# Kernel tuning notes

Hardware: AMD Instinct MI355X
Metric: run time of the kernel (lower is better)

The kernel has to match this reference:

```python
"""One inference step (prompt group + sample group) of a 2-layer hybrid decoder trunk.

Each layer uses Hymba-style parallel head groups. A single combined input projection
w_in (D_MODEL -> PROJ_WIDTH) is partitioned column-wise as
[q | f | i | g | B | C | h]. The first four blocks (each HGRN_WIDTH wide) feed mixer A,
an HGRN2 gated linear recurrence with state expansion: 4 heads of head_dim 128, state
128x128 per head, with a layer-wise growing forget-gate lower bound. The last three
blocks (each CONV_WIDTH wide) feed mixer B, a short gated convolution
y = B * conv3(C * h) with a depthwise causal width-3 convolution. The two group outputs
are concatenated and passed through a single output projection w_out. A dense
squared-ReLU MLP follows. Both sublayers use DeepNorm post-normalisation:
x <- LayerNorm(alpha * x + sublayer(x)).

Inputs:
  x_prompt   (BATCH, SEQ, D_MODEL)             new sequences, positions 0..SEQ-1
  x_sample   (DEC_BATCH, DEC_SEQ, D_MODEL)     new tokens at positions PAST_LEN..PAST_LEN+DEC_SEQ-1
  state_hgrn (DEPTH, DEC_BATCH, HGRN_HEADS, HGRN_HEAD_DIM, HGRN_HEAD_DIM)  HGRN2 matrix states
  state_conv (DEPTH, DEC_BATCH, CONV_K-1, CONV_WIDTH)  last CONV_K-1 conv input rows (C*h)
  weights (stacked over DEPTH).
Returns the tuple:
  (y_prompt          (BATCH, SEQ, D_MODEL),
   y_sample          (DEC_BATCH, DEC_SEQ, D_MODEL),
   new_hgrn_prompt   (DEPTH, BATCH, HGRN_HEADS, HGRN_HEAD_DIM, HGRN_HEAD_DIM),
   new_conv_prompt   (DEPTH, BATCH, CONV_K-1, CONV_WIDTH),
   new_hgrn_sample   (DEPTH, DEC_BATCH, HGRN_HEADS, HGRN_HEAD_DIM, HGRN_HEAD_DIM),
   new_conv_sample   (DEPTH, DEC_BATCH, CONV_K-1, CONV_WIDTH))
"""
import math
import jax
import jax.numpy as jnp
from jax import lax

D_MODEL = 1024
BATCH = 8
SEQ = 2048
DEPTH = 2
DEC_BATCH = 128
DEC_SEQ = 8

MIX_WIDTH = D_MODEL
HGRN_WIDTH = MIX_WIDTH // 2
CONV_WIDTH = MIX_WIDTH - HGRN_WIDTH
HGRN_HEAD_DIM = 128
HGRN_HEADS = HGRN_WIDTH // HGRN_HEAD_DIM
CONV_K = 3
D_FF = 4 * D_MODEL
CHUNK = 64
PROJ_WIDTH = 4 * HGRN_WIDTH + 3 * CONV_WIDTH
SPLITS = (HGRN_WIDTH, 2 * HGRN_WIDTH, 3 * HGRN_WIDTH, 4 * HGRN_WIDTH,
          4 * HGRN_WIDTH + CONV_WIDTH, 4 * HGRN_WIDTH + 2 * CONV_WIDTH)
ALPHA = float((2 * DEPTH) ** 0.25)
BETA = float((8 * DEPTH) ** -0.25)
LN_EPS = 1e-5
RMS_EPS = 1e-6


def _layer_norm(x, g, b):
    xf = x.astype(jnp.float32)
    mu = jnp.mean(xf, axis=-1, keepdims=True)
    xc = xf - mu
    var = jnp.mean(xc * xc, axis=-1, keepdims=True)
    y = xc * lax.rsqrt(var + LN_EPS) * g.astype(jnp.float32) + b.astype(jnp.float32)
    return y.astype(x.dtype)


def _hgrn2(q, log_f, k, v, s0):
    """Per-token causal HGRN2 recurrence evaluated in chunks.
    S_t = diag(f_t) S_{t-1} + k_t outer v_t,  o_t = S_t^T q_t,  k_t = 1 - f_t.
    q, log_f, k: (B, T, H, DK); v: (B, T, H, DV); s0: (B, H, DK, DV); all float32."""
    bsz, t_len, n_h, d_k = q.shape
    d_v = v.shape[-1]
    c = math.gcd(t_len, CHUNK)
    n = t_len // c

    def to_chunks(a):
        return jnp.moveaxis(a.reshape(bsz, n, c, *a.shape[2:]), 1, 0)

    causal = jnp.tril(jnp.ones((c, c), dtype=bool))[None, :, :, None, None]

    def step(s_prev, inp):
        qc, lfc, kc, vc = inp
        b = jnp.cumsum(lfc, axis=1)
        o_inter = jnp.einsum('bthk,bhkv->bthv', qc * jnp.exp(b), s_prev)
        diff = b[:, :, None] - b[:, None, :]
        decay = jnp.exp(jnp.where(causal, diff, -jnp.inf))
        scores = jnp.einsum('bthk,btshk,bshk->bhts', qc, decay, kc)
        o_intra = jnp.einsum('bhts,bshv->bthv', scores, vc)
        b_last = b[:, -1]
        k_dec = kc * jnp.exp(b_last[:, None] - b)
        s_new = jnp.exp(b_last)[..., None] * s_prev + jnp.einsum('bshk,bshv->bhkv', k_dec, vc)
        return s_new, o_inter + o_intra

    s_fin, o = lax.scan(step, s0, (to_chunks(q), to_chunks(log_f), to_chunks(k), to_chunks(v)))
    o = jnp.moveaxis(o, 0, 1).reshape(bsz, t_len, n_h, d_v)
    return o, s_fin


def _layer(x, s_hgrn, conv_buf, lb, w_in, conv_w, onorm_g, w_out,
           ln1_g, ln1_b, w_ff1, w_ff2, ln2_g, ln2_b):
    bsz, t_len, _ = x.shape
    f32 = jnp.float32
    proj = jnp.einsum('btd,dp->btp', x, w_in)
    q, f_pre, i_val, g, gate_b, gate_c, h = jnp.split(proj, SPLITS, axis=-1)

    shp = (bsz, t_len, HGRN_HEADS, HGRN_HEAD_DIM)
    qh = jax.nn.silu(q.astype(f32)).reshape(shp)
    lbh = lb.reshape(HGRN_HEADS, HGRN_HEAD_DIM)
    log_f = jnp.logaddexp(jnp.log(lbh), jnp.log1p(-lbh) + jax.nn.log_sigmoid(f_pre.astype(f32).reshape(shp)))
    kh = -jnp.expm1(log_f)
    vh = i_val.astype(f32).reshape(shp)
    o, s_new = _hgrn2(qh, log_f, kh, vh, s_hgrn.astype(f32))
    o = o * lax.rsqrt(jnp.mean(o * o, axis=-1, keepdims=True) + RMS_EPS)
    o = o.reshape(bsz, t_len, HGRN_WIDTH) * onorm_g.astype(f32) * jax.nn.silu(g.astype(f32))

    u = gate_c * h
    full = jnp.concatenate([conv_buf.astype(u.dtype), u], axis=1)
    conv_out = sum(conv_w[j] * full[:, j:j + t_len] for j in range(CONV_K))
    yc = gate_b * conv_out
    new_buf = full[:, t_len:]

    mix = jnp.einsum('btm,md->btd', jnp.concatenate([o.astype(x.dtype), yc], axis=-1), w_out)
    x = _layer_norm(ALPHA * x + mix, ln1_g, ln1_b)

    hid = jnp.square(jax.nn.relu(jnp.einsum('btd,df->btf', x, w_ff1)))
    x = _layer_norm(ALPHA * x + jnp.einsum('btf,fd->btd', hid, w_ff2), ln2_g, ln2_b)
    return x, s_new, new_buf


def setup_inputs(seed: int = 0) -> dict:
    key = jax.random.key(seed)
    ks = jax.random.split(key, 16)
    nrm = jax.random.normal
    x_prompt = nrm(ks[0], (BATCH, SEQ, D_MODEL), jnp.float32)
    x_sample = nrm(ks[1], (DEC_BATCH, DEC_SEQ, D_MODEL), jnp.float32)
    state_hgrn = 0.5 * nrm(ks[2], (DEPTH, DEC_BATCH, HGRN_HEADS, HGRN_HEAD_DIM, HGRN_HEAD_DIM), jnp.float32)
    state_conv = 0.5 * nrm(ks[3], (DEPTH, DEC_BATCH, CONV_K - 1, CONV_WIDTH), jnp.float32)
    col_scale = jnp.concatenate([
        jnp.ones((2 * HGRN_WIDTH,), jnp.float32), jnp.full((HGRN_WIDTH,), BETA, jnp.float32),
        jnp.ones((HGRN_WIDTH + 2 * CONV_WIDTH,), jnp.float32), jnp.full((CONV_WIDTH,), BETA, jnp.float32)])
    w_in = nrm(ks[4], (DEPTH, D_MODEL, PROJ_WIDTH), jnp.float32) * (D_MODEL ** -0.5) * col_scale
    lb_logits = nrm(ks[5], (DEPTH, HGRN_WIDTH), jnp.float32)
    conv_w = nrm(ks[6], (DEPTH, CONV_K, CONV_WIDTH), jnp.float32) * (CONV_K ** -0.5)
    onorm_g = 1.0 + 0.01 * nrm(ks[7], (DEPTH, HGRN_WIDTH), jnp.float32)
    w_out = nrm(ks[8], (DEPTH, MIX_WIDTH, D_MODEL), jnp.float32) * (MIX_WIDTH ** -0.5) * BETA
    ln1_g = 1.0 + 0.01 * nrm(ks[9], (DEPTH, D_MODEL), jnp.float32)
    ln1_b = 0.01 * nrm(ks[10], (DEPTH, D_MODEL), jnp.float32)
    w_ff1 = nrm(ks[11], (DEPTH, D_MODEL, D_FF), jnp.float32) * (D_MODEL ** -0.5) * BETA
    w_ff2 = nrm(ks[12], (DEPTH, D_FF, D_MODEL), jnp.float32) * (D_FF ** -0.5) * BETA
    ln2_g = 1.0 + 0.01 * nrm(ks[13], (DEPTH, D_MODEL), jnp.float32)
    ln2_b = 0.01 * nrm(ks[14], (DEPTH, D_MODEL), jnp.float32)
    return {"x_prompt": x_prompt, "x_sample": x_sample,
            "state_hgrn": state_hgrn, "state_conv": state_conv,
            "w_in": w_in, "lb_logits": lb_logits, "conv_w": conv_w, "onorm_g": onorm_g,
            "w_out": w_out, "ln1_g": ln1_g, "ln1_b": ln1_b,
            "w_ff1": w_ff1, "w_ff2": w_ff2, "ln2_g": ln2_g, "ln2_b": ln2_b}


def reference(x_prompt, x_sample, state_hgrn, state_conv, w_in, lb_logits, conv_w, onorm_g,
              w_out, ln1_g, ln1_b, w_ff1, w_ff2, ln2_g, ln2_b):
    p = jax.nn.softmax(lb_logits.astype(jnp.float32), axis=0)
    cum = jnp.cumsum(p, axis=0)
    lower_bounds = cum - cum[0:1]

    yp, ys = x_prompt, x_sample
    hp_list, cp_list, hs_list, cs_list = [], [], [], []
    for l in range(DEPTH):
        weights = (w_in[l], conv_w[l], onorm_g[l], w_out[l], ln1_g[l], ln1_b[l],
                   w_ff1[l], w_ff2[l], ln2_g[l], ln2_b[l])
        s0 = jnp.zeros((BATCH, HGRN_HEADS, HGRN_HEAD_DIM, HGRN_HEAD_DIM), jnp.float32)
        b0 = jnp.zeros((BATCH, CONV_K - 1, CONV_WIDTH), x_prompt.dtype)
        yp, hp, cp = _layer(yp, s0, b0, lower_bounds[l], *weights)
        ys, hs, cs = _layer(ys, state_hgrn[l], state_conv[l], lower_bounds[l], *weights)
        hp_list.append(hp.astype(x_prompt.dtype))
        cp_list.append(cp.astype(x_prompt.dtype))
        hs_list.append(hs.astype(state_hgrn.dtype))
        cs_list.append(cs.astype(state_conv.dtype))
    new_hgrn_prompt = jnp.stack(hp_list, axis=0)
    new_conv_prompt = jnp.stack(cp_list, axis=0)
    new_hgrn_sample = jnp.stack(hs_list, axis=0)
    new_conv_sample = jnp.stack(cs_list, axis=0)
    return (yp, ys, new_hgrn_prompt, new_conv_prompt, new_hgrn_sample, new_conv_sample)
```

## Files before the change

kernel.hip:

```cpp
#include <hip/hip_runtime.h>
#include <hip/hip_cooperative_groups.h>
#include <cstdio>
#include <cstdint>
namespace cg = cooperative_groups;
#define MK_N_LAUNCHES 1
#define REPMASK 0
namespace pg8 {
#define PG8_LAS __attribute__((address_space(3)))
typedef unsigned short bf16_t;
typedef short bf16x8 __attribute__((ext_vector_type(8)));
typedef float f32x4 __attribute__((ext_vector_type(4)));
typedef unsigned u32x4 __attribute__((ext_vector_type(4)));
constexpr int BM = 256, BK = 64, HALF = 128, HTB = HALF * BK * 2  , STAGE_BYTES = 8 * HTB, NXCD = 8, WGM = 8;

__host__ __device__ __forceinline__ int lds_byte(int r, int c) { const int st = (r >> 4) * 2 + (c >> 5), rr = r & 15, cc = c & 31, ob = rr * 64 + cc * 2; return st * 1024 + (ob ^ (((ob >> 9) & 1) << 5)); }
__host__ __device__ __forceinline__ void stage_rc(int b, int& R, int& C) { const int st = b / 1024, sb = b % 1024, swz = sb ^ (((sb >> 9) & 1) << 5); R = (st >> 1) * 16 + swz / 64; C = (st & 1) * 32 + (swz % 64) / 2; }
__host__ __device__ __forceinline__ int perm32(int rho) { const int n = rho >> 4, i = rho & 15; return 8 * (i >> 2) + 4 * n + (i & 3); }

struct Unit { int pm, pn; };
struct Gemm { const bf16_t* A; const bf16_t* Bt; int M, N, K; };

struct StaticOrder {
    int nM, nN, nwg, G, c;
    __host__ __device__ void init(int M, int N, int G_, int c_) { nM = M / BM; nN = N / BM; nwg = nM * nN; G = G_; c = c_; }
    __host__ __device__ bool next(int i, Unit& u) const {
        const long L = (long)i * G + c; if (L >= nwg) return false;
        int wgid = (int)L; { const int q = nwg / NXCD, r = nwg % NXCD, xcd = wgid % NXCD, off = wgid / NXCD; wgid = (xcd < r ? xcd * (q + 1) : r * (q + 1) + (xcd - r) * q) + off; }
        const int nig = WGM * nN, gid = wgid / nig, fm = gid * WGM, gsz = (nM - fm) < WGM ? (nM - fm) : WGM;
        u.pm = fm + ((wgid % nig) % gsz); u.pn = (wgid % nig) / gsz; return true;
    }
    __device__ __forceinline__ void a_ready(const Unit&) const {}
    __device__ __forceinline__ void done(const Unit&) const {}
};

__device__ __forceinline__ unsigned cvt_pk_bf16(float lo, float hi) { unsigned r; asm volatile("v_cvt_pk_bf16_f32 %0, %1, %2" : "=v"(r) : "v"(lo), "v"(hi)); return r; }
template <class Epi, class Sched, bool ALIGN_EPI = false, bool SP2 = false>
__device__ __forceinline__ void gemm_phase(PG8_LAS unsigned char* lds, const Gemm g, const Sched& S, const Epi& E) {
    int tid_ = threadIdx.x; asm volatile("" : "+v"(tid_));
    const int tid = tid_, wid = __builtin_amdgcn_readfirstlane(tid >> 6), lane = tid & 63, wr = wid >> 2, wc = wid & 3, fr = lane & 15, fq = lane >> 4;
    const int K = g.K, nt = K / BK;
    unsigned voffA[2], voffB[2];
#pragma unroll
    for (int i = 0; i < 2; ++i) { int R, C; stage_rc(tid * 16 + i * 8192, R, C); const int Rb = Epi::PERM ? ((R & ~31) + perm32(R & 31)) : R;
        voffA[i] = (unsigned)(R * K + C) * 2u; voffB[i] = (unsigned)(Rb * K + C) * 2u; }
    const size_t kstep = (size_t)(BK * 2);
    const size_t hstep = (size_t)HALF * K * 2;
    const size_t tstep = 2 * hstep;
    const unsigned ldsw = (unsigned)wid * 1024u;
    const int aoff = lds_byte(wr * 64 + fr, fq * 8), boff = lds_byte(wc * 32 + fr, fq * 8);
#define PG8_SA(b, h) (((b) * 2 + (h)) * HTB)
#define PG8_SB(b, h) ((4 + (b) * 2 + (h)) * HTB)
#define PG8_STAGE(bufoff, gbase, voff) do { _Pragma("unroll") for (int _i = 0; _i < 2; ++_i) \
        __builtin_amdgcn_global_load_lds((const unsigned*)((const char*)(gbase) + (voff)[_i]), (PG8_LAS unsigned*)(lds + (bufoff) + ldsw + _i * 8192), 16, 0, 0); } while (0)
#define PG8_LDA(dst, b, h) do { _Pragma("unroll") for (int m = 0; m < 4; ++m) _Pragma("unroll") for (int k = 0; k < 2; ++k) dst[m][k] = *(const PG8_LAS bf16x8*)(lds + PG8_SA(b, h) + aoff + m * 2048 + k * 1024); } while (0)
#define PG8_LDB(dst, b, h) do { _Pragma("unroll") for (int n = 0; n < 2; ++n) _Pragma("unroll") for (int k = 0; k < 2; ++k) dst[n][k] = *(const PG8_LAS bf16x8*)(lds + PG8_SB(b, h) + boff + n * 2048 + k * 1024); } while (0)
#define PG8_MMA(ai, bj, At, Bt) do { __builtin_amdgcn_s_setprio(1); _Pragma("unroll") for (int m = 0; m < 4; ++m) _Pragma("unroll") for (int n = 0; n < 2; ++n) _Pragma("unroll") for (int k = 0; k < 2; ++k) \
        acc[ai][bj][m][n] = __builtin_amdgcn_mfma_f32_16x16x32_bf16(Bt[n][k], At[m][k], acc[ai][bj][m][n], 0, 0, 0); __builtin_amdgcn_s_setprio(0); } while (0)
#define PG8_WAIT_V(n) asm volatile("s_waitcnt vmcnt(" #n ")" ::: "memory")
#define PG8_WAIT_L(n) asm volatile("s_waitcnt lgkmcnt(" #n ")" ::: "memory")
#define PG8_BAR __builtin_amdgcn_s_barrier()
#define PG8_SCHED __builtin_amdgcn_sched_barrier(0)
    Unit cur, nxt; int ui = 0;
    if (!S.next(0, cur)) return;
    f32x4 acc[2][2][4][2];
#pragma unroll
    for (int a = 0; a < 2; ++a)
#pragma unroll
        for (int b = 0; b < 2; ++b)
#pragma unroll
            for (int m = 0; m < 4; ++m)
#pragma unroll
                for (int n = 0; n < 2; ++n) acc[a][b][m][n] = (f32x4){0.f, 0.f, 0.f, 0.f};
    bf16x8 At[4][2], B0[2][2], B1[2][2];
    const char* cA = (const char*)g.A + (size_t)cur.pm * tstep; const char* cB = (const char*)g.Bt + (size_t)cur.pn * tstep;
    S.a_ready(cur);
    if constexpr (SP2) {
        PG8_STAGE(PG8_SB(0, 0), cB, voffB); PG8_STAGE(PG8_SB(0, 1), cB + hstep, voffB); PG8_STAGE(PG8_SA(0, 0), cA, voffA); PG8_STAGE(PG8_SA(0, 1), cA + hstep, voffA);
        if (wr == 1) PG8_BAR;
        PG8_WAIT_V(2); PG8_BAR;
        PG8_STAGE(PG8_SB(1, 0), cB + kstep, voffB); PG8_STAGE(PG8_SA(1, 0), cA + kstep, voffA); PG8_STAGE(PG8_SB(1, 1), cB + hstep + kstep, voffB);
        PG8_WAIT_V(6); PG8_BAR;
    } else {
        PG8_STAGE(PG8_SB(0, 0), cB, voffB); PG8_STAGE(PG8_SA(0, 0), cA, voffA); PG8_STAGE(PG8_SB(0, 1), cB + hstep, voffB); PG8_STAGE(PG8_SA(0, 1), cA + hstep, voffA);
        if (wr == 1) PG8_BAR;
        PG8_WAIT_V(4); PG8_BAR;
        PG8_STAGE(PG8_SB(1, 0), cB + kstep, voffB); PG8_STAGE(PG8_SA(1, 0), cA + kstep, voffA); PG8_STAGE(PG8_SB(1, 1), cB + hstep + kstep, voffB);
        PG8_WAIT_V(6); PG8_BAR;
    }
    for (;;) {
        const bool has_next = S.next(ui + 1, nxt);
        const char* nA = has_next ? (const char*)g.A + (size_t)nxt.pm * tstep : cA; const char* nB = has_next ? (const char*)g.Bt + (size_t)nxt.pn * tstep : cB;
        for (int t = 0; t < nt; t += 2) {
            const bool last = (t == nt - 2);
            const char* a1 = cA + (size_t)(t + 1) * kstep;
            const char* a2 = last ? nA : cA + (size_t)(t + 2) * kstep; const char* b2 = last ? nB : cB + (size_t)(t + 2) * kstep;
            const char* a3 = a2 + kstep; const char* b3 = b2 + kstep;
            if (last && has_next) S.a_ready(nxt);
            if constexpr (SP2) {
            PG8_LDB(B0, 0, 0); PG8_LDB(B1, 0, 1); PG8_SCHED; PG8_LDA(At, 0, 0); PG8_STAGE(PG8_SA(1, 1), a1 + hstep, voffA);
            PG8_WAIT_V(8); PG8_WAIT_L(0); PG8_BAR; PG8_MMA(0, 0, At, B0); PG8_MMA(0, 1, At, B1); PG8_BAR; PG8_SCHED;
            PG8_LDA(At, 0, 1); PG8_STAGE(PG8_SB(0, 0), b2, voffB); PG8_STAGE(PG8_SB(0, 1), b2 + hstep, voffB); PG8_STAGE(PG8_SA(0, 0), a2, voffA);
            PG8_WAIT_V(8); PG8_WAIT_L(0); PG8_BAR; PG8_MMA(1, 0, At, B0); PG8_MMA(1, 1, At, B1); PG8_BAR; PG8_SCHED;
            PG8_LDB(B0, 1, 0); PG8_LDB(B1, 1, 1); PG8_SCHED; PG8_LDA(At, 1, 0); PG8_STAGE(PG8_SA(0, 1), a2 + hstep, voffA);
            PG8_WAIT_V(8); PG8_WAIT_L(0); PG8_BAR; PG8_MMA(0, 0, At, B0); PG8_MMA(0, 1, At, B1); PG8_BAR; PG8_SCHED;
            PG8_LDA(At, 1, 1); PG8_STAGE(PG8_SB(1, 0), b3, voffB); PG8_STAGE(PG8_SB(1, 1), b3 + hstep, voffB); PG8_STAGE(PG8_SA(1, 0), a3, voffA);
            PG8_WAIT_V(8); PG8_WAIT_L(0); PG8_BAR; PG8_MMA(1, 0, At, B0); PG8_MMA(1, 1, At, B1); PG8_BAR; PG8_SCHED;
            } else {
            PG8_LDB(B0, 0, 0); PG8_SCHED; PG8_LDA(At, 0, 0); PG8_STAGE(PG8_SA(1, 1), a1 + hstep, voffA);
            PG8_WAIT_L(8); PG8_BAR; PG8_WAIT_L(0); PG8_MMA(0, 0, At, B0); PG8_BAR; PG8_SCHED;
            PG8_LDB(B1, 0, 1); PG8_STAGE(PG8_SB(0, 0), b2, voffB);
            PG8_BAR; PG8_WAIT_L(0); PG8_MMA(0, 1, At, B1); PG8_BAR;
            PG8_LDA(At, 0, 1); PG8_STAGE(PG8_SA(0, 0), a2, voffA);
            PG8_BAR; PG8_WAIT_L(0); PG8_MMA(1, 0, At, B0); PG8_BAR; PG8_SCHED;
            PG8_STAGE(PG8_SB(0, 1), b2 + hstep, voffB);
            PG8_WAIT_V(6); PG8_BAR; PG8_MMA(1, 1, At, B1); PG8_BAR;
            PG8_LDB(B0, 1, 0); PG8_SCHED; PG8_LDA(At, 1, 0); PG8_STAGE(PG8_SA(0, 1), a2 + hstep, voffA);
            PG8_WAIT_L(8); PG8_BAR; PG8_WAIT_L(0); PG8_MMA(0, 0, At, B0); PG8_BAR; PG8_SCHED;
            PG8_LDB(B1, 1, 1); PG8_STAGE(PG8_SB(1, 0), b3, voffB);
            PG8_BAR; PG8_WAIT_L(0); PG8_MMA(0, 1, At, B1); PG8_BAR;
            PG8_LDA(At, 1, 1); PG8_STAGE(PG8_SA(1, 0), a3, voffA);
            PG8_BAR; PG8_WAIT_L(0); PG8_MMA(1, 0, At, B0); PG8_BAR; PG8_SCHED;
            PG8_STAGE(PG8_SB(1, 1), b3 + hstep, voffB);
            PG8_WAIT_V(6); PG8_BAR; PG8_MMA(1, 1, At, B1); PG8_BAR;
            }
        }
        if constexpr (ALIGN_EPI) { if (wr == 0) PG8_BAR; }
        if constexpr (!Epi::AFTER_DRAIN) { E(acc, cur, wr, wc, fr, fq); S.done(cur); }
        if (!has_next) break;
#pragma unroll
        for (int a = 0; a < 2; ++a)
#pragma unroll
            for (int b = 0; b < 2; ++b)
#pragma unroll
                for (int m = 0; m < 4; ++m)
#pragma unroll
                    for (int n = 0; n < 2; ++n) acc[a][b][m][n] = (f32x4){0.f, 0.f, 0.f, 0.f};
        cur = nxt; cA = nA; cB = nB; ++ui;
        if constexpr (ALIGN_EPI) { if (wr == 1) PG8_BAR; }
    }
    PG8_WAIT_V(0);
    if constexpr (!ALIGN_EPI) { if (wr == 0) PG8_BAR; }
    PG8_BAR;
    if constexpr (Epi::AFTER_DRAIN) { E.fused(acc, cur, wr, wc, fr, fq, lds, wid, lane); S.done(cur); }
#undef PG8_SA
#undef PG8_SB
#undef PG8_STAGE
#undef PG8_LDA
#undef PG8_LDB
#undef PG8_MMA
#undef PG8_WAIT_V
#undef PG8_WAIT_L
#undef PG8_BAR
#undef PG8_SCHED
}
}

#ifndef REPMASK
#define REPMASK 0
#endif
#ifndef EXTRA_SYNC
#define EXTRA_SYNC 0
#endif
#ifndef PHMASK
#define PHMASK 1023
#endif
#ifndef MK_N_LAUNCHES
#define MK_N_LAUNCHES 1
#endif
#define LAS __attribute__((address_space(3)))
typedef unsigned short bf16;
typedef unsigned u32x4 __attribute__((ext_vector_type(4)));
typedef unsigned u32x2 __attribute__((ext_vector_type(2)));
typedef float f32x4 __attribute__((ext_vector_type(4)));
typedef short bf16x8 __attribute__((ext_vector_type(8)));
typedef LAS unsigned char* ldsp;

constexpr int TP = 16384, TS = 1024, TT = TP + TS, DM = 1024, FF = 4096, PW = 3584, HW = 512;
constexpr int SEQ = 2048, NCHUNK = 32, NPU = 1024  , NSU = 512  ;
constexpr float ALPHA = 1.4142135623730951f, LN_EPS = 1e-5f, RMS_EPS = 1e-6f;
constexpr size_t MiB = 1u << 20;
constexpr size_t WS_DEC = 1 * MiB, WS_W = 2 * MiB, W_LAYER = 25 * MiB, W_IN = 0, W_OUT = 7 * MiB, W_FF1 = 9 * MiB, W_FF2 = 17 * MiB;
constexpr size_t WS_XB = 52 * MiB, WS_MIX = 86 * MiB, WS_BIG = 120 * MiB;
constexpr size_t WS_QB = WS_BIG, WS_LF = WS_BIG + 17 * MiB, WS_VB = WS_BIG + 51 * MiB, WS_GB = WS_BIG + 68 * MiB, WS_BB = WS_BIG + 85 * MiB, WS_UB = WS_BIG + 102 * MiB;
constexpr size_t WS_HID = WS_BIG, WS_END = 256 * MiB;
constexpr size_t O_Y = 0, O_HP = (size_t)TT * DM, O_CP = O_HP + 2 * 8 * 4 * 16384, O_HS = O_CP + 2 * 8 * 2 * 512, O_CS = O_HS + (size_t)2 * 128 * 4 * 16384, O_END = O_CS + 2 * 128 * 2 * 512;
constexpr int LDS_BYTES = 147456;
constexpr int NPHASE = 19;
constexpr int CW_BAR = 4096;

__device__ __forceinline__ float bflo(unsigned w) { return __uint_as_float(w << 16); }
__device__ __forceinline__ float bfhi(unsigned w) { return __uint_as_float(w & 0xffff0000u); }
__device__ __forceinline__ float bf1(bf16 h) { return __uint_as_float(((unsigned)h) << 16); }
__device__ __forceinline__ unsigned pk(float lo, float hi) { return pg8::cvt_pk_bf16(lo, hi); }
__device__ __forceinline__ bf16 tobf(float x) { return (bf16)(pg8::cvt_pk_bf16(x, 0.f) & 0xffffu); }
__device__ __forceinline__ float silu_f(float x) { return x / (1.f + __expf(-x)); }
__device__ __forceinline__ float wave_sum(float v) {
#pragma unroll
    for (int o = 1; o < 64; o <<= 1) v += __shfl_xor(v, o);
    return v;
}
#define MFMA16(a, b, c) __builtin_amdgcn_mfma_f32_16x16x32_bf16((a), (b), (c), 0, 0, 0)

struct EpiProj {
    static constexpr bool PERM = true, AFTER_DRAIN = false;
    bf16 *QB, *VB, *GB, *BB, *UB; float* LF; const float* lbl; int layer;
    __device__ __forceinline__ void operator()(const f32x4 (&acc)[2][2][4][2], const pg8::Unit& u, int wr, int wc, int fr, int fq) const {
        const int row0 = u.pm * 256 + wr * 64 + fr, cw = wc * 32 + 8 * fq;
        if (u.pn >= 10) {
            const int col = (u.pn - 10) * 128 + cw;
#pragma unroll
            for (int ai = 0; ai < 2; ++ai)
#pragma unroll
                for (int m = 0; m < 4; ++m) {
                    const f32x4 v0 = acc[ai][0][m][0] * acc[ai][1][m][0], v1 = acc[ai][0][m][1] * acc[ai][1][m][1];
                    u32x4 w; w.x = pk(v0[0], v0[1]); w.y = pk(v0[2], v0[3]); w.z = pk(v1[0], v1[1]); w.w = pk(v1[2], v1[3]);
                    *(u32x4*)(UB + (size_t)(row0 + ai * 128 + m * 16) * HW + col) = w;
                }
        } else {
            const int blk = u.pn >> 1, cb = (u.pn & 1) * 256 + cw;
            if (blk == 1) {
                f32x4 lb[2][2];
#pragma unroll
                for (int bj = 0; bj < 2; ++bj)
#pragma unroll
                    for (int n = 0; n < 2; ++n)
#pragma unroll
                        for (int e = 0; e < 4; ++e) { const int col = cb + bj * 128 + 4 * n + e; lb[bj][n][e] = (layer == 0) ? 0.f : 1.f / (1.f + __expf(lbl[col] - lbl[HW + col])); }
#pragma unroll
                for (int ai = 0; ai < 2; ++ai)
#pragma unroll
                    for (int m = 0; m < 4; ++m)
#pragma unroll
                        for (int bj = 0; bj < 2; ++bj) {
                            float* dst = LF + (size_t)(row0 + ai * 128 + m * 16) * HW + cb + bj * 128;
#pragma unroll
                            for (int n = 0; n < 2; ++n) {
                                f32x4 o;
#pragma unroll
                                for (int e = 0; e < 4; ++e) {
                                    const float z = acc[ai][bj][m][n][e], l = lb[bj][n][e];
// ... 15 lines not shown
                            f32x4 v0 = acc[ai][bj][m][0], v1 = acc[ai][bj][m][1];
                            if (act) {
#pragma unroll
                                for (int e = 0; e < 4; ++e) { v0[e] = silu_f(v0[e]); v1[e] = silu_f(v1[e]); }
                            }
                            u32x4 w; w.x = pk(v0[0], v0[1]); w.y = pk(v0[2], v0[3]); w.z = pk(v1[0], v1[1]); w.w = pk(v1[2], v1[3]);
                            *(u32x4*)(dst0 + (size_t)(row0 + ai * 128 + m * 16) * HW + cb + bj * 128) = w;
                        }
            }
        }
    }
};
struct EpiRes {
    static constexpr bool PERM = true, AFTER_DRAIN = false;
    const bf16* res; bf16* out;
    __device__ __forceinline__ void operator()(const f32x4 (&acc)[2][2][4][2], const pg8::Unit& u, int wr, int wc, int fr, int fq) const {
        const int row0 = u.pm * 256 + wr * 64 + fr, c0 = u.pn * 256 + wc * 32 + 8 * fq;
#pragma unroll
        for (int ai = 0; ai < 2; ++ai)
#pragma unroll
            for (int m = 0; m < 4; ++m)
#pragma unroll
                for (int bj = 0; bj < 2; ++bj) {
                    const size_t off = (size_t)(row0 + ai * 128 + m * 16) * DM + c0 + bj * 128;
                    const u32x4 r = *(const u32x4*)(res + off);
                    const f32x4 a0 = acc[ai][bj][m][0], a1 = acc[ai][bj][m][1];
                    u32x4 w;
                    w.x = pk(a0[0] + ALPHA * bflo(r.x), a0[1] + ALPHA * bfhi(r.x)); w.y = pk(a0[2] + ALPHA * bflo(r.y), a0[3] + ALPHA * bfhi(r.y));
                    w.z = pk(a1[0] + ALPHA * bflo(r.z), a1[1] + ALPHA * bfhi(r.z)); w.w = pk(a1[2] + ALPHA * bflo(r.w), a1[3] + ALPHA * bfhi(r.w));
                    *(u32x4*)(out + off) = w;
                }
    }
};
struct EpiRelu2 {
    static constexpr bool PERM = true, AFTER_DRAIN = false;
    bf16* out;
    __device__ __forceinline__ void operator()(const f32x4 (&acc)[2][2][4][2], const pg8::Unit& u, int wr, int wc, int fr, int fq) const {
        const int row0 = u.pm * 256 + wr * 64 + fr, c0 = u.pn * 256 + wc * 32 + 8 * fq;
#pragma unroll
        for (int ai = 0; ai < 2; ++ai)
#pragma unroll
            for (int m = 0; m < 4; ++m)
#pragma unroll
                for (int bj = 0; bj < 2; ++bj) {
                    f32x4 a0 = acc[ai][bj][m][0], a1 = acc[ai][bj][m][1];
#pragma unroll
                    for (int e = 0; e < 4; ++e) { const float x = fmaxf(a0[e], 0.f), y = fmaxf(a1[e], 0.f); a0[e] = x * x; a1[e] = y * y; }
                    u32x4 w; w.x = pk(a0[0], a0[1]); w.y = pk(a0[2], a0[3]); w.z = pk(a1[0], a1[1]); w.w = pk(a1[2], a1[3]);
                    *(u32x4*)(out + (size_t)(row0 + ai * 128 + m * 16) * FF + c0 + bj * 128) = w;
                }
    }
};

__device__ __forceinline__ int remap_in(int n0) {
    if (n0 < 2560) return n0;
    if (n0 < 3072) { const int c = n0 - 2560; return 2560 + 256 * (c >> 7) + (c & 127); }
    const int c = n0 - 3072; return 2560 + 256 * (c >> 7) + 128 + (c & 127);
}
__device__ __forceinline__ void transpose_item(const float* W, int K, int N, bf16* WT, bool remap, LAS float* scr, int item, int lane) {
    const int nblk = N / 32, kb = item / nblk, nb = item % nblk, k0 = 64 * kb, n0 = 32 * nb;
    const int d0 = remap ? remap_in(n0) : n0;
#pragma unroll 8
    for (int i = 0; i < 32; ++i) { const int kk = 2 * i + (lane >> 5); scr[kk * 33 + (lane & 31)] = W[(size_t)(k0 + kk) * N + n0 + (lane & 31)]; }
    asm volatile("s_waitcnt lgkmcnt(0)" ::: "memory");
    const int c = lane & 7;
#pragma unroll
    for (int j = 0; j < 4; ++j) { const int n = (lane >> 3) + 8 * j; const LAS float* s = scr + (8 * c) * 33 + n;
        u32x4 o; o.x = pk(s[0 * 33], s[1 * 33]); o.y = pk(s[2 * 33], s[3 * 33]); o.z = pk(s[4 * 33], s[5 * 33]); o.w = pk(s[6 * 33], s[7 * 33]);
        *(u32x4*)(WT + (size_t)(d0 + n) * K + k0 + 8 * c) = o; }
    asm volatile("s_waitcnt lgkmcnt(0)" ::: "memory");
}
__device__ __forceinline__ void p0_phase(ldsp lds, const float* const* in, unsigned char* ws, int gw, int ngw, int wave, int lane) {
    LAS float* scr = (LAS float*)(lds + wave * 16384);
    constexpr int I_IN = 16 * 112, I_OUT = 16 * 32, I_F1 = 16 * 128, I_F2 = 64 * 32, I_L = I_IN + I_OUT + I_F1 + I_F2;
    for (int it = gw; it < 2 * I_L; it += ngw) {
        const int l = it / I_L; int r = it % I_L;
        unsigned char* wl = ws + WS_W + (size_t)l * W_LAYER;
        if (r < I_IN) { transpose_item(in[4] + (size_t)l * DM * PW, DM, PW, (bf16*)(wl + W_IN), true, scr, r, lane); continue; } r -= I_IN;
        if (r < I_OUT) { transpose_item(in[8] + (size_t)l * DM * DM, DM, DM, (bf16*)(wl + W_OUT), false, scr, r, lane); continue; } r -= I_OUT;
        if (r < I_F1) { transpose_item(in[11] + (size_t)l * DM * FF, DM, FF, (bf16*)(wl + W_FF1), false, scr, r, lane); continue; } r -= I_F1;
        transpose_item(in[12] + (size_t)l * FF * DM, FF, DM, (bf16*)(wl + W_FF2), false, scr, r, lane);
    }
    bf16* XB = (bf16*)(ws + WS_XB);
    for (int r = gw; r < TT; r += ngw) {
        const float* src = (r < TP) ? in[0] + (size_t)r * DM : in[1] + (size_t)(r - TP) * DM;
#pragma unroll
        for (int j = 0; j < 4; ++j) { const f32x4 v = *(const f32x4*)(src + 4 * lane + 256 * j); u32x2 w; w.x = pk(v[0], v[1]); w.y = pk(v[2], v[3]); *(u32x2*)(XB + (size_t)r * DM + 4 * lane + 256 * j) = w; }
    }
}

constexpr int L_BS = 0, L_QS = 32768, L_KS = 50176, L_KT = 32768, L_VT = 67584, L_ST = 86016, L_PP = 120832, L_SEG = 130048, L_RED = 132096;
constexpr int RS128 = 272, RS64 = 144;

__device__ __forceinline__ void load_cumsum(ldsp lds, const float* LF, int tok0, int h, float (&kk)[16], int tid) {
    LAS float* BS = (LAS float*)(lds + L_BS); LAS float* SEG = (LAS float*)(lds + L_SEG);
#pragma unroll
    for (int j = 0; j < 4; ++j) { const int idx = tid + 512 * j, t = idx >> 5, c4 = idx & 31;
        *(LAS f32x4*)(BS + t * 128 + 4 * c4) = *(const f32x4*)(LF + (size_t)(tok0 + t) * HW + h * 128 + 4 * c4); }
    __syncthreads();
    const int c = tid & 127, sg = tid >> 7;
    float run = 0.f;
#pragma unroll
    for (int i = 0; i < 16; ++i) { const int t = sg * 16 + i; const float lf = BS[t * 128 + c]; kk[i] = -expm1f(lf); run += lf; BS[t * 128 + c] = run; }
    SEG[sg * 128 + c] = run;
    __syncthreads();
    float off = 0.f;
// ... 208 lines not shown
        const float* dp = DEC + bh * 32 * 128 + k;
        f32x4 l0[8], l1[8]; float d0[8], d1[8];
#pragma unroll
        for (int j = 0; j < 8; ++j) { l0[j] = *(const f32x4*)(Lp + (size_t)j * 16384); d0[j] = dp[j * 128]; }
#pragma unroll
        for (int n0 = 0; n0 < NCHUNK; n0 += 16) {
#pragma unroll
            for (int j = 0; j < 8; ++j) { l1[j] = *(const f32x4*)(Lp + (size_t)(n0 + 8 + j) * 16384); d1[j] = dp[(n0 + 8 + j) * 128]; }
#pragma unroll
            for (int j = 0; j < 8; ++j) { *(f32x4*)(Lp + (size_t)(n0 + j) * 16384) = S; S = S * d0[j] + l0[j]; }
            if (n0 + 16 < NCHUNK) {
#pragma unroll
                for (int j = 0; j < 8; ++j) { l0[j] = *(const f32x4*)(Lp + (size_t)(n0 + 16 + j) * 16384); d0[j] = dp[(n0 + 16 + j) * 128]; }
            }
#pragma unroll
            for (int j = 0; j < 8; ++j) { *(f32x4*)(Lp + (size_t)(n0 + 8 + j) * 16384) = S; S = S * d1[j] + l1[j]; }
        }
        *(f32x4*)(out + O_HP + ((size_t)layer * 32 + bh) * 16384 + k * 128 + 4 * v4) = S;
    }
    for (int g = gtid; g < TT * 64; g += ngt) {
        const int r = g >> 6, c = (g & 63) * 8;
        int t, bsm = -1, row0;
        if (r < TP) { t = r & (SEQ - 1); row0 = r - t; } else { const int q = r - TP; t = q & 7; bsm = q >> 3; row0 = r - t; }
        float u0[8], u1[8], u2[8];
        { const u32x4 w = *(const u32x4*)(UB + (size_t)r * HW + c); u2[0] = bflo(w.x); u2[1] = bfhi(w.x); u2[2] = bflo(w.y); u2[3] = bfhi(w.y); u2[4] = bflo(w.z); u2[5] = bfhi(w.z); u2[6] = bflo(w.w); u2[7] = bfhi(w.w); }
        if (t >= 1) { const u32x4 w = *(const u32x4*)(UB + (size_t)(r - 1) * HW + c); u1[0] = bflo(w.x); u1[1] = bfhi(w.x); u1[2] = bflo(w.y); u1[3] = bfhi(w.y); u1[4] = bflo(w.z); u1[5] = bfhi(w.z); u1[6] = bflo(w.w); u1[7] = bfhi(w.w); }
        else {
#pragma unroll
            for (int e = 0; e < 8; ++e) u1[e] = (bsm >= 0) ? state_conv[(((size_t)layer * 128 + bsm) * 2 + 1) * HW + c + e] : 0.f;
        }
        if (t >= 2) { const u32x4 w = *(const u32x4*)(UB + (size_t)(r - 2) * HW + c); u0[0] = bflo(w.x); u0[1] = bfhi(w.x); u0[2] = bflo(w.y); u0[3] = bfhi(w.y); u0[4] = bflo(w.z); u0[5] = bfhi(w.z); u0[6] = bflo(w.w); u0[7] = bfhi(w.w); }
        else {
#pragma unroll
            for (int e = 0; e < 8; ++e) u0[e] = (bsm >= 0) ? state_conv[(((size_t)layer * 128 + bsm) * 2 + t) * HW + c + e] : 0.f;
        }
        const u32x4 gb = *(const u32x4*)(BB + (size_t)r * HW + c);
        float gv[8] = {bflo(gb.x), bfhi(gb.x), bflo(gb.y), bfhi(gb.y), bflo(gb.z), bfhi(gb.z), bflo(gb.w), bfhi(gb.w)};
        float y[8];
#pragma unroll
        for (int e = 0; e < 8; ++e) { const float w0 = conv_w[(layer * 3 + 0) * HW + c + e], w1 = conv_w[(layer * 3 + 1) * HW + c + e], w2 = conv_w[(layer * 3 + 2) * HW + c + e];
            y[e] = gv[e] * (w0 * u0[e] + w1 * u1[e] + w2 * u2[e]); }
        u32x4 w; w.x = pk(y[0], y[1]); w.y = pk(y[2], y[3]); w.z = pk(y[4], y[5]); w.w = pk(y[6], y[7]);
        *(u32x4*)(MIX + (size_t)r * DM + HW + c) = w;
        (void)row0;
        if (bsm < 0) { if (t >= SEQ - 2) { float* d = out + O_CP + (((size_t)layer * 8 + (r >> 11)) * 2 + (t - (SEQ - 2))) * HW + c;
#pragma unroll
                for (int e = 0; e < 8; ++e) d[e] = u2[e]; } }
        else { if (t >= 6) { float* d = out + O_CS + (((size_t)layer * 128 + bsm) * 2 + (t - 6)) * HW + c;
#pragma unroll
                for (int e = 0; e < 8; ++e) d[e] = u2[e]; } }
    }
}

__device__ __forceinline__ void ln_phase(bf16* X, const float* g, const float* bta, float* yout, int gw, int ngw, int lane) {
    for (int r = gw; r < TT; r += ngw) {
        bf16* xr = X + (size_t)r * DM;
        const u32x4 a0 = *(const u32x4*)(xr + 8 * lane), a1 = *(const u32x4*)(xr + 512 + 8 * lane);
        float v[16] = {bflo(a0.x), bfhi(a0.x), bflo(a0.y), bfhi(a0.y), bflo(a0.z), bfhi(a0.z), bflo(a0.w), bfhi(a0.w),
                       bflo(a1.x), bfhi(a1.x), bflo(a1.y), bfhi(a1.y), bflo(a1.z), bfhi(a1.z), bflo(a1.w), bfhi(a1.w)};
        float s = 0.f;
#pragma unroll
        for (int e = 0; e < 16; ++e) s += v[e];
        const float mean = wave_sum(s) * (1.f / DM);
        float s2 = 0.f;
#pragma unroll
        for (int e = 0; e < 16; ++e) { v[e] -= mean; s2 += v[e] * v[e]; }
        const float rstd = rsqrtf(wave_sum(s2) * (1.f / DM) + LN_EPS);
#pragma unroll
        for (int hf = 0; hf < 2; ++hf) {
            const int c = hf * 512 + 8 * lane;
            const f32x4 g0 = *(const f32x4*)(g + c), g1 = *(const f32x4*)(g + c + 4), b0 = *(const f32x4*)(bta + c), b1 = *(const f32x4*)(bta + c + 4);
            f32x4 y0, y1;
#pragma unroll
            for (int e = 0; e < 4; ++e) { y0[e] = v[hf * 8 + e] * rstd * g0[e] + b0[e]; y1[e] = v[hf * 8 + 4 + e] * rstd * g1[e] + b1[e]; }
            u32x4 w; w.x = pk(y0[0], y0[1]); w.y = pk(y0[2], y0[3]); w.z = pk(y1[0], y1[1]); w.w = pk(y1[2], y1[3]);
            *(u32x4*)(xr + c) = w;
            if (yout) { *(f32x4*)(yout + (size_t)r * DM + c) = y0; *(f32x4*)(yout + (size_t)r * DM + c + 4) = y1; }
        }
    }
}

#define RLX_AGENT __ATOMIC_RELAXED, __HIP_MEMORY_SCOPE_AGENT
#define XB_TMO      128
#define XB_XCNT(j)  (256  + 64 * (j))
#define XB_XSUB(j)  (1280 + 64 * (j))
#define XB_XGEN(j)  (2304 + 64 * (j))
#define XB_TOP      3328
#define XB_TOPGEN   3392
#define XCD_BAR_WORDS 3456
#define XB_SPIN_CAP (1u << 18)

__device__ __forceinline__ unsigned xb_ld(unsigned* p)              { return __hip_atomic_load(p, __ATOMIC_RELAXED, __HIP_MEMORY_SCOPE_AGENT); }
__device__ __forceinline__ unsigned xb_add(unsigned* p, unsigned v) { return __hip_atomic_fetch_add(p, v, __ATOMIC_RELAXED, __HIP_MEMORY_SCOPE_AGENT); }
__device__ __forceinline__ unsigned xb_xcc_id() { return (unsigned)__builtin_amdgcn_s_getreg((3 << 11) | 20) & 0xFu; }
#define XB_SPIN(cond, bar) do { unsigned _sp = 0; while (cond) { __builtin_amdgcn_s_sleep(1); \
    if ((++_sp & 255u) == 0u) { if (xb_ld(&(bar)[XB_TMO])) break; if (_sp > XB_SPIN_CAP) { atomicAdd(&(bar)[XB_TMO], 1u); break; } } } } while (0)

struct XcdBarrier {
    unsigned* bar; unsigned x;
    volatile LAS unsigned* st;
};

__device__ __forceinline__ XcdBarrier xcd_barrier_post(unsigned* bar, volatile LAS unsigned* st) {
    XcdBarrier b; b.bar = bar; b.x = xb_xcc_id(); b.st = st;
    if (threadIdx.x == 0) (void)xb_add(&bar[XB_XCNT(b.x)], 1u);
    return b;
}
__device__ __forceinline__ void xcd_barrier_complete(unsigned* bar, unsigned x, unsigned& nloc, unsigned& nx) {
    const unsigned G = gridDim.x * gridDim.y * gridDim.z;
    unsigned sum, cnt, mine, sp = 0u;
    for (;;) {
        sum = 0u; cnt = 0u; mine = 0u;
// ... 10 lines not shown
    asm volatile("s_waitcnt vmcnt(0)" ::: "memory");
    __syncthreads();
    if (threadIdx.x == 0) {
        unsigned* bar = b.bar;
        __builtin_amdgcn_s_waitcnt(0);
        unsigned nloc = b.st[0], nx = b.st[1];
        if (nloc == 0u) { xcd_barrier_complete(bar, b.x, nloc, nx); b.st[0] = nloc; b.st[1] = nx; }
        const unsigned old = xb_add(&bar[XB_XSUB(b.x)], 1u);
        const unsigned gen = old / nloc;
        if (old + 1u == (gen + 1u) * nloc) {
            __builtin_amdgcn_fence(__ATOMIC_RELEASE, "agent");
            asm volatile("s_waitcnt vmcnt(0)" ::: "memory");
            const unsigned og = xb_add(&bar[XB_TOP], 1u);
            const unsigned tg = og / nx;
            if (og + 1u == (tg + 1u) * nx) xb_add(&bar[XB_TOPGEN], 1u);
            else XB_SPIN(xb_ld(&bar[XB_TOPGEN]) == tg, bar);
            __builtin_amdgcn_fence(__ATOMIC_ACQUIRE, "agent");
            xb_add(&bar[XB_XGEN(b.x)], 1u);
            asm volatile("s_waitcnt vmcnt(0)" ::: "memory");
        } else {
            XB_SPIN(xb_ld(&bar[XB_XGEN(b.x)]) == gen, bar);
            __builtin_amdgcn_fence(__ATOMIC_ACQUIRE, "agent");
            asm volatile("s_waitcnt vmcnt(0)" ::: "memory");
        }
    }
    __syncthreads();
}

struct Args { const float* in[15]; float* out; unsigned char* ws; int ph_lo, ph_hi; };
__global__ void __launch_bounds__(512, 2) mk_fwd(Args a) {
    extern __shared__ __attribute__((aligned(16))) unsigned char lds_raw[];
    ldsp lds = (ldsp)lds_raw;
    cg::grid_group grid = cg::this_grid();
    const int G = gridDim.x, bx = blockIdx.x;
    volatile LAS unsigned* bst = (volatile LAS unsigned*)(lds + LDS_BYTES - 64);
    if (threadIdx.x < 2) bst[threadIdx.x] = 0u;
    __syncthreads();
    const XcdBarrier bar = xcd_barrier_post((unsigned*)a.ws + CW_BAR, bst);
    for (int ph = a.ph_lo; ph < a.ph_hi; ++ph) {
        int tid = threadIdx.x; asm volatile("" : "+v"(tid));
        unsigned char* ws = a.ws; asm volatile("" : "+s"(ws));
        float* out = a.out; asm volatile("" : "+s"(out));
        const int lane = tid & 63, wave = __builtin_amdgcn_readfirstlane(tid >> 6);
        const int gw = bx * 8 + wave, ngw = G * 8;
        bf16* XB = (bf16*)(ws + WS_XB); bf16* MIX = (bf16*)(ws + WS_MIX); bf16* X1 = (bf16*)out; float* Lbuf = out; float* DEC = (float*)(ws + WS_DEC);
        bf16* QB = (bf16*)(ws + WS_QB); float* LF = (float*)(ws + WS_LF); bf16* VB = (bf16*)(ws + WS_VB); bf16* GB = (bf16*)(ws + WS_GB); bf16* BB = (bf16*)(ws + WS_BB); bf16* UB = (bf16*)(ws + WS_UB);
        bf16* HID = (bf16*)(ws + WS_HID);
        if (ph == 0 && (PHMASK & 512)) {
            p0_phase(lds, a.in, ws, gw, ngw, wave, lane);
        } else {
            const int layer = (ph - 1) / 9, kind = (ph - 1) % 9;
            const unsigned char* wl = ws + WS_W + (size_t)layer * W_LAYER;
            if (kind == 0 && (PHMASK & 1)) {
                pg8::Gemm g{(const bf16*)XB, (const bf16*)(wl + W_IN), TT, PW, DM}; pg8::StaticOrder S; S.init(TT, PW, G, bx);
                EpiProj E{QB, VB, GB, BB, UB, LF, a.in[5], layer};
                pg8::gemm_phase<EpiProj, pg8::StaticOrder, true, true>(lds, g, S, E);
            } else if (kind == 1 && (PHMASK & 2)) {
                for (int u = bx; u < NPU + NSU; u += G) {
                    __syncthreads();
                    if (u < NPU) h1_prompt_unit(lds, u, LF, VB, Lbuf, DEC, tid, wave, lane);
                    else h_sample_unit(lds, u - NPU, layer, LF, QB, VB, GB, a.in[2], a.in[7], MIX, out, tid, wave, lane);
                }
            } else if (kind == 2 && (PHMASK & 4)) {
                h2_phase(layer, Lbuf, DEC, out, UB, BB, a.in[3], a.in[6], MIX, bx * 512 + tid, G * 512);
            } else if (kind == 3 && (PHMASK & 8)) {
                for (int u = bx; u < NPU; u += G) { __syncthreads(); h3_prompt_unit(lds, u, layer, LF, QB, VB, GB, Lbuf, a.in[7], MIX, tid, wave, lane); }
            } else if ((kind == 4 || kind == 7) && (PHMASK & 16)) {
                const bool second = (kind == 7);
                pg8::Gemm g{second ? (const bf16*)HID : (const bf16*)MIX, (const bf16*)(wl + (second ? W_FF2 : W_OUT)), TT, DM, second ? FF : DM}; pg8::StaticOrder S; S.init(TT, DM, G, bx);
                EpiRes E{second ? (const bf16*)X1 : (const bf16*)XB, second ? XB : X1};
                pg8::gemm_phase<EpiRes, pg8::StaticOrder, true, true>(lds, g, S, E);
            } else if (kind == 5 && (PHMASK & 32)) {
                ln_phase(X1, a.in[9] + layer * DM, a.in[10] + layer * DM, nullptr, gw, ngw, lane);
            } else if (kind == 6 && (PHMASK & 64)) {
                pg8::Gemm g{(const bf16*)X1, (const bf16*)(wl + W_FF1), TT, FF, DM}; pg8::StaticOrder S; S.init(TT, FF, G, bx);
                EpiRelu2 E{HID};
                pg8::gemm_phase<EpiRelu2, pg8::StaticOrder, true, true>(lds, g, S, E);
            } else if (PHMASK & 256) {
                ln_phase(XB, a.in[13] + layer * DM, a.in[14] + layer * DM, (layer == 1) ? out + O_Y : nullptr, gw, ngw, lane);
            }
        }
        if (ph + 1 < a.ph_hi) { if (ph == a.ph_lo) grid.sync(); else xcd_barrier(bar); }
    }
}

extern "C" void kernel_launch(void* const* d_in, const int* in_sizes, int n_in, void* d_out, int out_size, void* d_ws, size_t ws_size, hipStream_t stream) {
    static int grid = 0;
    if (grid == 0) {
        if (n_in != 15 || in_sizes[0] != TP * DM || (size_t)out_size != O_END || ws_size < WS_END) {
            fprintf(stderr, "kernel_launch: unexpected shapes (n_in %d in0 %d out %d ws %zu); nothing launched\n", n_in, n_in > 0 ? in_sizes[0] : -1, out_size, ws_size); grid = -1; return; }
        int dev = 0, cus = 0, per_cu = 0;
        (void)hipGetDevice(&dev); (void)hipDeviceGetAttribute(&cus, hipDeviceAttributeMultiprocessorCount, dev);
        if (hipFuncSetAttribute((const void*)mk_fwd, hipFuncAttributeMaxDynamicSharedMemorySize, LDS_BYTES) != hipSuccess) { fprintf(stderr, "kernel_launch: hipFuncSetAttribute failed\n"); grid = -1; return; }
        if (hipOccupancyMaxActiveBlocksPerMultiprocessor(&per_cu, (const void*)mk_fwd, 512, LDS_BYTES) != hipSuccess || per_cu < 1) { fprintf(stderr, "kernel_launch: occupancy query says %d\n", per_cu); per_cu = 1; }
        (void)hipGetLastError();
        grid = cus > 0 ? cus : 256;
    }
    if (grid < 0) return;
    if (hipMemsetAsync(d_ws, 0, 65536, stream) != hipSuccess) { fprintf(stderr, "kernel_launch: memset failed\n"); return; }
    Args a{};
    for (int i = 0; i < 15; ++i) a.in[i] = (const float*)d_in[i];
    a.out = (float*)d_out; a.ws = (unsigned char*)d_ws;
    for (int lo = 0; lo < NPHASE; lo += (MK_N_LAUNCHES == 1 ? NPHASE : 1))
      for (int rep = 0; rep < ((MK_N_LAUNCHES != 1 && lo > 0 && ((REPMASK >> ((lo - 1) % 9)) & 1)) ? 2 : 1); ++rep) {
        a.ph_lo = lo; a.ph_hi = (MK_N_LAUNCHES == 1) ? NPHASE : lo + 1;
        void* args[] = {&a};
        const hipError_t e = hipLaunchCooperativeKernel((const void*)mk_fwd, dim3(grid), dim3(512), args, LDS_BYTES, stream);
        if (e != hipSuccess) { fprintf(stderr, "kernel_launch: cooperative launch failed: %s (grid %d)\n", hipGetErrorString(e), grid); break; }
    }
}
```

Baseline: 1.650 ms.

## Split-K the sample-row output and FF2 GEMMs, reduce partials in LayerNorm

The residual GEMMs (w_out and w_ff2) are split into a prompt-row pass with the existing residual epilogue and a sample-row pass that uses split-K (4 or 8 slices) writing fp32 partials to workspace. The following LayerNorm phase sums the partials for the sample rows, and slice 0 carries the alpha-scaled residual. The aim is to fill the grid during the small decode-token GEMM, which otherwise has too few 256x256 tiles. The cost is extra fp32 partial traffic, a second GEMM pass per phase, and reuse of workspace regions as partial buffers.

```diff
diff --git a/kernel.hip b/kernel.hip
--- a/kernel.hip
+++ b/kernel.hip
@@ -17,8 +17,8 @@
 __host__ __device__ __forceinline__ void stage_rc(int b, int& R, int& C) { const int st = b / 1024, sb = b % 1024, swz = sb ^ (((sb >> 9) & 1) << 5); R = (st >> 1) * 16 + swz / 64; C = (st & 1) * 32 + (swz % 64) / 2; }
 __host__ __device__ __forceinline__ int perm32(int rho) { const int n = rho >> 4, i = rho & 15; return 8 * (i >> 2) + 4 * n + (i & 3); }
 
-struct Unit { int pm, pn; };
-struct Gemm { const bf16_t* A; const bf16_t* Bt; int M, N, K; };
+struct Unit { int pm, pn, ks; };
+struct Gemm { const bf16_t* A; const bf16_t* Bt; int M, N, K, ld; };
 
 struct StaticOrder {
     int nM, nN, nwg, G, c;
@@ -27,18 +27,29 @@
         const long L = (long)i * G + c; if (L >= nwg) return false;
         int wgid = (int)L; { const int q = nwg / NXCD, r = nwg % NXCD, xcd = wgid % NXCD, off = wgid / NXCD; wgid = (xcd < r ? xcd * (q + 1) : r * (q + 1) + (xcd - r) * q) + off; }
         const int nig = WGM * nN, gid = wgid / nig, fm = gid * WGM, gsz = (nM - fm) < WGM ? (nM - fm) : WGM;
-        u.pm = fm + ((wgid % nig) % gsz); u.pn = (wgid % nig) / gsz; return true;
+        u.pm = fm + ((wgid % nig) % gsz); u.pn = (wgid % nig) / gsz; u.ks = 0; return true;
     }
     __device__ __forceinline__ void a_ready(const Unit&) const {}
     __device__ __forceinline__ void done(const Unit&) const {}
 };
+struct SplitOrder {
+    int pm0, nN, nsplit, total, G, c;
+    __host__ __device__ void init(int pm0_, int npm, int N, int nsplit_, int G_, int c_) { pm0 = pm0_; nN = N / BM; nsplit = nsplit_; total = npm * nN * nsplit_; G = G_; c = c_; }
+    __host__ __device__ bool next(int i, Unit& u) const {
+        const int L = i * G + c; if (L >= total) return false;
+        u.ks = L % nsplit; const int tile = L / nsplit; u.pn = tile % nN; u.pm = pm0 + tile / nN; return true;
+    }
+    __device__ __forceinline__ void a_ready(const Unit&) const {}
+    __device__ __forceinline__ void done(const Unit&) const {}
+};
+
 
 __device__ __forceinline__ unsigned cvt_pk_bf16(float lo, float hi) { unsigned r; asm volatile("v_cvt_pk_bf16_f32 %0, %1, %2" : "=v"(r) : "v"(lo), "v"(hi)); return r; }
 template <class Epi, class Sched, bool ALIGN_EPI = false, bool SP2 = false>
 __device__ __forceinline__ void gemm_phase(PG8_LAS unsigned char* lds, const Gemm g, const Sched& S, const Epi& E) {
     int tid_ = threadIdx.x; asm volatile("" : "+v"(tid_));
     const int tid = tid_, wid = __builtin_amdgcn_readfirstlane(tid >> 6), lane = tid & 63, wr = wid >> 2, wc = wid & 3, fr = lane & 15, fq = lane >> 4;
-    const int K = g.K, nt = K / BK;
+    const int K = g.ld, nt = g.K / BK;
     unsigned voffA[2], voffB[2];
 #pragma unroll
     for (int i = 0; i < 2; ++i) { int R, C; stage_rc(tid * 16 + i * 8192, R, C); const int Rb = Epi::PERM ? ((R & ~31) + perm32(R & 31)) : R;
@@ -72,7 +83,8 @@
 #pragma unroll
                 for (int n = 0; n < 2; ++n) acc[a][b][m][n] = (f32x4){0.f, 0.f, 0.f, 0.f};
     bf16x8 At[4][2], B0[2][2], B1[2][2];
-    const char* cA = (const char*)g.A + (size_t)cur.pm * tstep; const char* cB = (const char*)g.Bt + (size_t)cur.pn * tstep;
+    const size_t kslice = (size_t)g.K * 2;
+    const char* cA = (const char*)g.A + (size_t)cur.pm * tstep + (size_t)cur.ks * kslice; const char* cB = (const char*)g.Bt + (size_t)cur.pn * tstep + (size_t)cur.ks * kslice;
     S.a_ready(cur);
     if constexpr (SP2) {
         PG8_STAGE(PG8_SB(0, 0), cB, voffB); PG8_STAGE(PG8_SB(0, 1), cB + hstep, voffB); PG8_STAGE(PG8_SA(0, 0), cA, voffA); PG8_STAGE(PG8_SA(0, 1), cA + hstep, voffA);
@@ -89,7 +101,7 @@
     }
     for (;;) {
         const bool has_next = S.next(ui + 1, nxt);
-        const char* nA = has_next ? (const char*)g.A + (size_t)nxt.pm * tstep : cA; const char* nB = has_next ? (const char*)g.Bt + (size_t)nxt.pn * tstep : cB;
+        const char* nA = has_next ? (const char*)g.A + (size_t)nxt.pm * tstep + (size_t)nxt.ks * kslice : cA; const char* nB = has_next ? (const char*)g.Bt + (size_t)nxt.pn * tstep + (size_t)nxt.ks * kslice : cB;
         for (int t = 0; t < nt; t += 2) {
             const bool last = (t == nt - 2);
             const char* a1 = cA + (size_t)(t + 1) * kstep;
@@ -186,6 +198,8 @@
 constexpr size_t O_Y = 0, O_HP = (size_t)TT * DM, O_CP = O_HP + 2 * 8 * 4 * 16384, O_HS = O_CP + 2 * 8 * 2 * 512, O_CS = O_HS + (size_t)2 * 128 * 4 * 16384, O_END = O_CS + 2 * 128 * 2 * 512;
 constexpr int LDS_BYTES = 147456;
 constexpr int NPHASE = 19;
+constexpr int NSPLIT2 = 4, NSPLIT4 = 8;
+constexpr size_t WS_PART2 = WS_BIG  , WS_PART4 = WS_MIX  ;
 constexpr int CW_BAR = 4096;
 
 __device__ __forceinline__ float bflo(unsigned w) { return __uint_as_float(w << 16); }
@@ -307,6 +321,28 @@
     }
 };
 
+struct EpiPart {
+    static constexpr bool PERM = true, AFTER_DRAIN = false;
+    float* part; const bf16* res;
+    __device__ __forceinline__ void operator()(const f32x4 (&acc)[2][2][4][2], const pg8::Unit& u, int wr, int wc, int fr, int fq) const {
+        const int row0 = u.pm * 256 + wr * 64 + fr - TP, c0 = u.pn * 256 + wc * 32 + 8 * fq;
+        float* base = part + (size_t)u.ks * TS * DM;
+#pragma unroll
+        for (int ai = 0; ai < 2; ++ai)
+#pragma unroll
+            for (int m = 0; m < 4; ++m)
+#pragma unroll
+                for (int bj = 0; bj < 2; ++bj) {
+                    float* d = base + (size_t)(row0 + ai * 128 + m * 16) * DM + c0 + bj * 128;
+                    f32x4 a0 = acc[ai][bj][m][0], a1 = acc[ai][bj][m][1];
+                    if (u.ks == 0) { const u32x4 r = *(const u32x4*)(res + (size_t)(row0 + TP + ai * 128 + m * 16) * DM + c0 + bj * 128);
+                        a0[0] += ALPHA * bflo(r.x); a0[1] += ALPHA * bfhi(r.x); a0[2] += ALPHA * bflo(r.y); a0[3] += ALPHA * bfhi(r.y);
+                        a1[0] += ALPHA * bflo(r.z); a1[1] += ALPHA * bfhi(r.z); a1[2] += ALPHA * bflo(r.w); a1[3] += ALPHA * bfhi(r.w); }
+                    *(f32x4*)d = a0; *(f32x4*)(d + 4) = a1;
+                }
+    }
+};
+
 __device__ __forceinline__ int remap_in(int n0) {
     if (n0 < 2560) return n0;
     if (n0 < 3072) { const int c = n0 - 2560; return 2560 + 256 * (c >> 7) + (c & 127); }
@@ -621,12 +657,25 @@
     }
 }
 
-__device__ __forceinline__ void ln_phase(bf16* X, const float* g, const float* bta, float* yout, int gw, int ngw, int lane) {
+__device__ __forceinline__ void ln_phase(bf16* X, const float* part, int nsplit, const float* g, const float* bta, float* yout, int gw, int ngw, int lane) {
     for (int r = gw; r < TT; r += ngw) {
         bf16* xr = X + (size_t)r * DM;
-        const u32x4 a0 = *(const u32x4*)(xr + 8 * lane), a1 = *(const u32x4*)(xr + 512 + 8 * lane);
-        float v[16] = {bflo(a0.x), bfhi(a0.x), bflo(a0.y), bfhi(a0.y), bflo(a0.z), bfhi(a0.z), bflo(a0.w), bfhi(a0.w),
-                       bflo(a1.x), bfhi(a1.x), bflo(a1.y), bfhi(a1.y), bflo(a1.z), bfhi(a1.z), bflo(a1.w), bfhi(a1.w)};
+        float v[16];
+        if (r < TP) {
+            const u32x4 a0 = *(const u32x4*)(xr + 8 * lane), a1 = *(const u32x4*)(xr + 512 + 8 * lane);
+            v[0] = bflo(a0.x); v[1] = bfhi(a0.x); v[2] = bflo(a0.y); v[3] = bfhi(a0.y); v[4] = bflo(a0.z); v[5] = bfhi(a0.z); v[6] = bflo(a0.w); v[7] = bfhi(a0.w);
+            v[8] = bflo(a1.x); v[9] = bfhi(a1.x); v[10] = bflo(a1.y); v[11] = bfhi(a1.y); v[12] = bflo(a1.z); v[13] = bfhi(a1.z); v[14] = bflo(a1.w); v[15] = bfhi(a1.w);
+        } else {
+#pragma unroll
+            for (int e = 0; e < 16; ++e) v[e] = 0.f;
+            for (int s = 0; s < nsplit; ++s) {
+                const float* pp = part + ((size_t)s * TS + (r - TP)) * DM;
+#pragma unroll
+                for (int hf = 0; hf < 2; ++hf) { const f32x4 p0 = *(const f32x4*)(pp + hf * 512 + 8 * lane), p1 = *(const f32x4*)(pp + hf * 512 + 8 * lane + 4);
+#pragma unroll
+                    for (int e = 0; e < 4; ++e) { v[hf * 8 + e] += p0[e]; v[hf * 8 + 4 + e] += p1[e]; } }
+            }
+        }
         float s = 0.f;
 #pragma unroll
         for (int e = 0; e < 16; ++e) s += v[e];
@@ -743,7 +792,7 @@
             const int layer = (ph - 1) / 9, kind = (ph - 1) % 9;
             const unsigned char* wl = ws + WS_W + (size_t)layer * W_LAYER;
             if (kind == 0 && (PHMASK & 1)) {
-                pg8::Gemm g{(const bf16*)XB, (const bf16*)(wl + W_IN), TT, PW, DM}; pg8::StaticOrder S; S.init(TT, PW, G, bx);
+                pg8::Gemm g{(const bf16*)XB, (const bf16*)(wl + W_IN), TT, PW, DM, DM}; pg8::StaticOrder S; S.init(TT, PW, G, bx);
                 EpiProj E{QB, VB, GB, BB, UB, LF, a.in[5], layer};
                 pg8::gemm_phase<EpiProj, pg8::StaticOrder, true, true>(lds, g, S, E);
             } else if (kind == 1 && (PHMASK & 2)) {
@@ -758,17 +807,26 @@
                 for (int u = bx; u < NPU; u += G) { __syncthreads(); h3_prompt_unit(lds, u, layer, LF, QB, VB, GB, Lbuf, a.in[7], MIX, tid, wave, lane); }
             } else if ((kind == 4 || kind == 7) && (PHMASK & 16)) {
                 const bool second = (kind == 7);
-                pg8::Gemm g{second ? (const bf16*)HID : (const bf16*)MIX, (const bf16*)(wl + (second ? W_FF2 : W_OUT)), TT, DM, second ? FF : DM}; pg8::StaticOrder S; S.init(TT, DM, G, bx);
-                EpiRes E{second ? (const bf16*)X1 : (const bf16*)XB, second ? XB : X1};
-                pg8::gemm_phase<EpiRes, pg8::StaticOrder, true, true>(lds, g, S, E);
+                const bf16* Aop = second ? (const bf16*)HID : (const bf16*)MIX; const bf16* Bop = (const bf16*)(wl + (second ? W_FF2 : W_OUT)); const int Kfull = second ? FF : DM;
+                {
+                    pg8::Gemm g{Aop, Bop, TP, DM, Kfull, Kfull}; pg8::StaticOrder S; S.init(TP, DM, G, bx);
+                    EpiRes E{second ? (const bf16*)X1 : (const bf16*)XB, second ? XB : X1};
+                    pg8::gemm_phase<EpiRes, pg8::StaticOrder, true, true>(lds, g, S, E);
+                }
+                {
+                    const int nsplit = second ? NSPLIT4 : NSPLIT2;
+                    pg8::Gemm g{Aop, Bop, TT, DM, Kfull / nsplit, Kfull}; pg8::SplitOrder S; S.init(TP / 256, TS / 256, DM, nsplit, G, bx);
+                    EpiPart E{(float*)(ws + (second ? WS_PART4 : WS_PART2)), second ? (const bf16*)X1 : (const bf16*)XB};
+                    pg8::gemm_phase<EpiPart, pg8::SplitOrder, true, true>(lds, g, S, E);
+                }
             } else if (kind == 5 && (PHMASK & 32)) {
-                ln_phase(X1, a.in[9] + layer * DM, a.in[10] + layer * DM, nullptr, gw, ngw, lane);
+                ln_phase(X1, (const float*)(ws + WS_PART2), NSPLIT2, a.in[9] + layer * DM, a.in[10] + layer * DM, nullptr, gw, ngw, lane);
             } else if (kind == 6 && (PHMASK & 64)) {
-                pg8::Gemm g{(const bf16*)X1, (const bf16*)(wl + W_FF1), TT, FF, DM}; pg8::StaticOrder S; S.init(TT, FF, G, bx);
+                pg8::Gemm g{(const bf16*)X1, (const bf16*)(wl + W_FF1), TT, FF, DM, DM}; pg8::StaticOrder S; S.init(TT, FF, G, bx);
                 EpiRelu2 E{HID};
                 pg8::gemm_phase<EpiRelu2, pg8::StaticOrder, true, true>(lds, g, S, E);
             } else if (PHMASK & 256) {
-                ln_phase(XB, a.in[13] + layer * DM, a.in[14] + layer * DM, (layer == 1) ? out + O_Y : nullptr, gw, ngw, lane);
+                ln_phase(XB, (const float*)(ws + WS_PART4), NSPLIT4, a.in[13] + layer * DM, a.in[14] + layer * DM, (layer == 1) ? out + O_Y : nullptr, gw, ngw, lane);
             }
         }
         if (ph + 1 < a.ph_hi) { if (ph == a.ph_lo) grid.sync(); else xcd_barrier(bar); }
```

New measurement: 1.573 ms. -4.7%, faster.
